# Performance work log

Hardware: AMD Instinct MI355X
Metric: run time of the kernel (lower is better)

Reference implementation:

```python
"""Hybrid bidirectional encoder block (1 layer), parallel head groups (Hymba-style).

Inputs:
  x          (BATCH, SEQ, D_MODEL)          residual stream
  norm_w     (D_MODEL,)                     pre-RMSNorm gain
  w_in       (D_MODEL, IN_WIDTH)            single combined input projection
  q_norm_w   (N_ATTN_HEADS, HEAD_DIM)       per-head query RMSNorm gains
  k_norm_w   (N_ATTN_HEADS, HEAD_DIM)       per-head key RMSNorm gains
  w_fourier  (N_FOURIER_GROUPS, HEAD_DIM, HEAD_DIM) per-group linear map after the 2-D DFT
  w_out      (MIX_WIDTH, D_MODEL)           single output projection
Output:
  y          (BATCH, SEQ, D_MODEL)

Layer: y = x + W_out [ silu(g_f) * Fourier(u_f) ; silu(g_a) * DilatedMix(q,k,v) ]
where (u_f, g_f, q, k, v, g_a) are column partitions of RMSNorm(x) @ W_in.
"""
import jax, jax.numpy as jnp
from jax import lax
import numpy as np

D_MODEL = 1024
BATCH = 8
SEQ = 8192
DEPTH = 1

HEAD_DIM = 64
MIX_WIDTH = D_MODEL
FOURIER_WIDTH = MIX_WIDTH // 2
ATTN_WIDTH = MIX_WIDTH - FOURIER_WIDTH
N_FOURIER_GROUPS = FOURIER_WIDTH // HEAD_DIM
N_SLOTS = ATTN_WIDTH // HEAD_DIM
DILATED_CONFIGS = ((128, 1), (512, 4), (2048, 16))
N_CFG = len(DILATED_CONFIGS)
N_ATTN_HEADS = N_SLOTS * N_CFG
QKV_WIDTH = N_ATTN_HEADS * HEAD_DIM
IN_WIDTH = 2 * FOURIER_WIDTH + 3 * QKV_WIDTH + ATTN_WIDTH
SPLIT_POINTS = tuple(int(p) for p in np.cumsum([FOURIER_WIDTH, FOURIER_WIDTH, QKV_WIDTH, QKV_WIDTH, QKV_WIDTH]))
NORM_EPS = 1e-6
MASK_VALUE = -1e30


def alibi_slopes(n):
    return 2.0 ** (-8.0 * jnp.arange(1, n + 1, dtype=jnp.float32) / n)


def rms_norm(t, w):
    t32 = t.astype(jnp.float32)
    return t32 * lax.rsqrt(jnp.mean(t32 * t32, axis=-1, keepdims=True) + NORM_EPS) * w.astype(jnp.float32)


def dilated_window_attention(q, k, v, window, dilation, slopes):
    """Bidirectional dilated sliding-window attention with ALiBi.

    Query t attends to keys t + j*dilation, |j| <= window / (2*dilation).
    Keys are gathered by stride: the sequence is split into `dilation` residue
    classes; inside each class the pattern is a contiguous band of radius R,
    evaluated with 3 neighbouring key blocks per query block of size R.
    q, k, v: (B, S, H, DH) float32 (q already normed and scaled).
    Returns out (B, S, H, DH) and log softmax denominator lse (B, S, H).
    """
    B, S, H, DH = q.shape
    radius = window // (2 * dilation)
    blk = radius
    L = S // dilation
    N = B * dilation
    nb = -(-L // blk)
    Lp = nb * blk

    def to_sub(t):
        return t.reshape(B, L, dilation, H, DH).transpose(0, 2, 1, 3, 4).reshape(N, L, H, DH)

    qs, ks, vs = to_sub(q), to_sub(k), to_sub(v)
    qb = jnp.pad(qs, ((0, 0), (0, Lp - L), (0, 0), (0, 0))).reshape(N, nb, blk, H, DH)
    pad_kv = ((0, 0), (blk, Lp - L + blk), (0, 0), (0, 0))
    kp = jnp.pad(ks, pad_kv).reshape(N, nb + 2, blk, H, DH)
    vp = jnp.pad(vs, pad_kv).reshape(N, nb + 2, blk, H, DH)
    kb = jnp.concatenate([kp[:, :-2], kp[:, 1:-1], kp[:, 2:]], axis=2)
    vb = jnp.concatenate([vp[:, :-2], vp[:, 1:-1], vp[:, 2:]], axis=2)

    scores = jnp.einsum('nbqhd,nbkhd->nbhqk', qb, kb)
    a = jnp.arange(blk)[:, None]
    c = jnp.arange(3 * blk)[None, :]
    rel = c - blk - a
    key_pos = jnp.arange(nb)[:, None, None] * blk - blk + c[None]
    valid = (jnp.abs(rel)[None] <= radius) & (key_pos >= 0) & (key_pos < L)
    dist = (jnp.abs(rel) * dilation).astype(jnp.float32)
    bias = -slopes[:, None, None] * dist[None]
    scores = jnp.where(valid[None, :, None], scores + bias[None, None], MASK_VALUE)

    m = jnp.max(scores, axis=-1, keepdims=True)
    p = jnp.exp(scores - m)
    s = jnp.sum(p, axis=-1, keepdims=True)
    o = jnp.einsum('nbhqk,nbkhd->nbqhd', p / s, vb)
    lse = (m + jnp.log(s))[..., 0].transpose(0, 1, 3, 2)

    o = o.reshape(N, Lp, H, DH)[:, :L].reshape(B, dilation, L, H, DH).transpose(0, 2, 1, 3, 4).reshape(B, S, H, DH)
    lse = lse.reshape(N, Lp, H)[:, :L].reshape(B, dilation, L, H).transpose(0, 2, 1, 3).reshape(B, S, H)
    return o, lse


def setup_inputs(seed: int = 0) -> dict:
    key = jax.random.key(seed)
    ks = jax.random.split(key, 7)
    x = jax.random.normal(ks[0], (BATCH, SEQ, D_MODEL), jnp.float32)
    norm_w = 1.0 + 0.02 * jax.random.normal(ks[1], (D_MODEL,), jnp.float32)
    w_in = jax.random.normal(ks[2], (D_MODEL, IN_WIDTH), jnp.float32) * D_MODEL ** -0.5
    q_norm_w = 1.0 + 0.02 * jax.random.normal(ks[3], (N_ATTN_HEADS, HEAD_DIM), jnp.float32)
    k_norm_w = 1.0 + 0.02 * jax.random.normal(ks[4], (N_ATTN_HEADS, HEAD_DIM), jnp.float32)
    w_fourier = jax.random.normal(ks[5], (N_FOURIER_GROUPS, HEAD_DIM, HEAD_DIM), jnp.float32) * HEAD_DIM ** -0.5
    w_out = jax.random.normal(ks[6], (MIX_WIDTH, D_MODEL), jnp.float32) * MIX_WIDTH ** -0.5
    return {"x": x, "norm_w": norm_w, "w_in": w_in, "q_norm_w": q_norm_w,
            "k_norm_w": k_norm_w, "w_fourier": w_fourier, "w_out": w_out}


def reference(x, norm_w, w_in, q_norm_w, k_norm_w, w_fourier, w_out):
    B, S, _ = x.shape
    slopes = alibi_slopes(N_SLOTS)
    h = x.astype(jnp.float32)
    for _layer in range(DEPTH):
        hn = rms_norm(h, norm_w)
        proj = hn @ w_in.astype(jnp.float32)
        u_f, g_f, q, k, v, g_a = jnp.split(proj, SPLIT_POINTS, axis=-1)

        u_f = u_f.reshape(B, S, N_FOURIER_GROUPS, HEAD_DIM)
        f = jnp.fft.fft2(u_f, axes=(1, 3), norm="ortho").real.astype(jnp.float32)
        f = jnp.einsum('bsgc,gcd->bsgd', f, w_fourier.astype(jnp.float32)).reshape(B, S, FOURIER_WIDTH)
        y_f = f * jax.nn.silu(g_f)

        q = rms_norm(q.reshape(B, S, N_ATTN_HEADS, HEAD_DIM), q_norm_w) * HEAD_DIM ** -0.5
        k = rms_norm(k.reshape(B, S, N_ATTN_HEADS, HEAD_DIM), k_norm_w)
        v = v.reshape(B, S, N_ATTN_HEADS, HEAD_DIM)
        outs, lses = [], []
        for c, (window, dilation) in enumerate(DILATED_CONFIGS):
            sl = slice(c * N_SLOTS, (c + 1) * N_SLOTS)
            o_c, lse_c = dilated_window_attention(q[:, :, sl], k[:, :, sl], v[:, :, sl], window, dilation, slopes)
            outs.append(o_c)
            lses.append(lse_c)
        alpha = jax.nn.softmax(jnp.stack(lses, axis=0), axis=0)
        o = jnp.sum(alpha[..., None] * jnp.stack(outs, axis=0), axis=0).reshape(B, S, ATTN_WIDTH)
        y_a = o * jax.nn.silu(g_a)

        mixed = jnp.concatenate([y_f, y_a], axis=-1) @ w_out.astype(jnp.float32)
        h = h + mixed
    return h.astype(x.dtype)
```

## Files before the change

kernel.hip:

```cpp
#include <hip/hip_runtime.h>
#include <hip/hip_cooperative_groups.h>
#include <cstdio>
#include <cstdint>
namespace cg = cooperative_groups;
namespace pg8 {
#define PG8_LAS __attribute__((address_space(3)))
typedef unsigned short bf16_t;
typedef short bf16x8 __attribute__((ext_vector_type(8)));
typedef float f32x4 __attribute__((ext_vector_type(4)));
typedef unsigned u32x4 __attribute__((ext_vector_type(4)));
constexpr int BM = 256, BK = 64, HALF = 128, HTB = HALF * BK * 2  , STAGE_BYTES = 8 * HTB, NXCD = 8, WGM = 8;

__host__ __device__ __forceinline__ int lds_byte(int r, int c) { const int st = (r >> 4) * 2 + (c >> 5), rr = r & 15, cc = c & 31, ob = rr * 64 + cc * 2; return st * 1024 + (ob ^ (((ob >> 9) & 1) << 5)); }
__host__ __device__ __forceinline__ void stage_rc(int b, int& R, int& C) { const int st = b / 1024, sb = b % 1024, swz = sb ^ (((sb >> 9) & 1) << 5); R = (st >> 1) * 16 + swz / 64; C = (st & 1) * 32 + (swz % 64) / 2; }
__host__ __device__ __forceinline__ int perm32(int rho) { const int n = rho >> 4, i = rho & 15; return 8 * (i >> 2) + 4 * n + (i & 3); }

struct Unit { int pm, pn; };
struct Gemm { const bf16_t* A; const bf16_t* Bt; int M, N, K; };

struct StaticOrder {
    int nM, nN, nwg, G, c, rep;
    __host__ __device__ void init(int M, int N, int G_, int c_, int rep_ = 1) { nM = M / BM; nN = N / BM; nwg = nM * nN; G = G_; c = c_; rep = rep_; }
    __host__ __device__ bool next(int i, Unit& u) const {
        const int per = (nwg + G - 1) / G; if (i >= per * rep) return false; const long L = (long)(i % per) * G + c; if (L >= nwg) return false;
// ... 60 lines not shown
        PG8_STAGE(PG8_SB(1, 0), cB + kstep, voffB); PG8_STAGE(PG8_SA(1, 0), cA + kstep, voffA); PG8_STAGE(PG8_SB(1, 1), cB + hstepB + kstep, voffB);
        PG8_WAIT_V(6); PG8_BAR;
    }
    for (;;) {
        const bool has_next = S.next(ui + 1, nxt);
        const char* nA = has_next ? (const char*)g.A + (size_t)nxt.pm * tstep : cA; const char* nB = has_next ? (const char*)g.Bt + (size_t)nxt.pn * tstep : cB;
        for (int t = 0; t < nt; t += 2) {
            const bool last = (t == nt - 2);
            const char* a1 = cA + (size_t)(t + 1) * kstep;
            const char* a2 = last ? nA : cA + (size_t)(t + 2) * kstep; const char* b2 = last ? nB : cB + (size_t)(t + 2) * kstep;
            const char* a3 = a2 + kstep; const char* b3 = b2 + kstep;
            if (last && has_next) S.a_ready(nxt);
            if constexpr (SP2) {
            PG8_LDB(B0, 0, 0); PG8_LDB(B1, 0, 1); PG8_SCHED; PG8_LDA(At, 0, 0); PG8_STAGE(PG8_SA(1, 1), a1 + hstep, voffA);
            PG8_WAIT_V(8); PG8_WAIT_L(0); PG8_BAR; PG8_MMA(0, 0, At, B0); PG8_MMA(0, 1, At, B1); PG8_BAR; PG8_SCHED;
            PG8_LDA(At, 0, 1); PG8_STAGE(PG8_SB(0, 0), b2, voffB); PG8_STAGE(PG8_SB(0, 1), b2 + hstepB, voffB); PG8_STAGE(PG8_SA(0, 0), a2, voffA);
            PG8_WAIT_V(8); PG8_WAIT_L(0); PG8_BAR; PG8_MMA(1, 0, At, B0); PG8_MMA(1, 1, At, B1); PG8_BAR; PG8_SCHED;
            PG8_LDB(B0, 1, 0); PG8_LDB(B1, 1, 1); PG8_SCHED; PG8_LDA(At, 1, 0); PG8_STAGE(PG8_SA(0, 1), a2 + hstep, voffA);
            PG8_WAIT_V(8); PG8_WAIT_L(0); PG8_BAR; PG8_MMA(0, 0, At, B0); PG8_MMA(0, 1, At, B1); PG8_BAR; PG8_SCHED;
            PG8_LDA(At, 1, 1); PG8_STAGE(PG8_SB(1, 0), b3, voffB); PG8_STAGE(PG8_SB(1, 1), b3 + hstepB, voffB); PG8_STAGE(PG8_SA(1, 0), a3, voffA);
            PG8_WAIT_V(8); PG8_WAIT_L(0); PG8_BAR; PG8_MMA(1, 0, At, B0); PG8_MMA(1, 1, At, B1); PG8_BAR; PG8_SCHED;
            } else {
            PG8_LDB(B0, 0, 0); PG8_SCHED; PG8_LDA(At, 0, 0); PG8_STAGE(PG8_SA(1, 1), a1 + hstep, voffA);
            PG8_WAIT_L(8); PG8_BAR; PG8_WAIT_L(0); PG8_MMA(0, 0, At, B0); PG8_BAR; PG8_SCHED;
            PG8_LDB(B1, 0, 1); PG8_STAGE(PG8_SB(0, 0), b2, voffB);
            PG8_BAR; PG8_WAIT_L(0); PG8_MMA(0, 1, At, B1); PG8_BAR;
            PG8_LDA(At, 0, 1); PG8_STAGE(PG8_SA(0, 0), a2, voffA);
            PG8_BAR; PG8_WAIT_L(0); PG8_MMA(1, 0, At, B0); PG8_BAR; PG8_SCHED;
            PG8_STAGE(PG8_SB(0, 1), b2 + hstepB, voffB);
            PG8_WAIT_V(6); PG8_BAR; PG8_MMA(1, 1, At, B1); PG8_BAR;
            PG8_LDB(B0, 1, 0); PG8_SCHED; PG8_LDA(At, 1, 0); PG8_STAGE(PG8_SA(0, 1), a2 + hstep, voffA);
            PG8_WAIT_L(8); PG8_BAR; PG8_WAIT_L(0); PG8_MMA(0, 0, At, B0); PG8_BAR; PG8_SCHED;
            PG8_LDB(B1, 1, 1); PG8_STAGE(PG8_SB(1, 0), b3, voffB);
            PG8_BAR; PG8_WAIT_L(0); PG8_MMA(0, 1, At, B1); PG8_BAR;
            PG8_LDA(At, 1, 1); PG8_STAGE(PG8_SA(1, 0), a3, voffA);
            PG8_BAR; PG8_WAIT_L(0); PG8_MMA(1, 0, At, B0); PG8_BAR; PG8_SCHED;
            PG8_STAGE(PG8_SB(1, 1), b3 + hstepB, voffB);
            PG8_WAIT_V(6); PG8_BAR; PG8_MMA(1, 1, At, B1); PG8_BAR;
            }
        }
        if constexpr (ALIGN_EPI) { if (wr == 0) PG8_BAR; }
        if constexpr (!Epi::AFTER_DRAIN) { E(acc, cur, wr, wc, fr, fq); S.done(cur); }
        if (!has_next) break;
#pragma unroll
        for (int a = 0; a < 2; ++a)
#pragma unroll
            for (int b = 0; b < 2; ++b)
#pragma unroll
                for (int m = 0; m < 4; ++m)
#pragma unroll
                    for (int n = 0; n < 2; ++n) acc[a][b][m][n] = (f32x4){0.f, 0.f, 0.f, 0.f};
        cur = nxt; cA = nA; cB = nB; ++ui;
        if constexpr (ALIGN_EPI) { if (wr == 1) PG8_BAR; }
    }
    PG8_WAIT_V(0);
    if constexpr (!ALIGN_EPI) { if (wr == 0) PG8_BAR; }
    PG8_BAR;
    if constexpr (Epi::AFTER_DRAIN) { E.fused(acc, cur, wr, wc, fr, fq, lds, wid, lane); S.done(cur); }
#undef PG8_SA
#undef PG8_SB
#undef PG8_STAGE
#undef PG8_LDA
#undef PG8_LDB
#undef PG8_MMA
#undef PG8_WAIT_V
#undef PG8_WAIT_L
#undef PG8_BAR
#undef PG8_SCHED
}
}
#define LAS __attribute__((address_space(3)))
typedef unsigned short bf16_t;
typedef short bf16x8 __attribute__((ext_vector_type(8)));
typedef short s16x4 __attribute__((ext_vector_type(4)));
typedef short v4i16_t __attribute__((ext_vector_type(4)));
typedef float f32x4 __attribute__((ext_vector_type(4)));
typedef float f32x16 __attribute__((ext_vector_type(16)));
typedef unsigned u32x4 __attribute__((ext_vector_type(4)));
typedef unsigned u32x2 __attribute__((ext_vector_type(2)));

constexpr int SEQ = 8192, DM = 1024, MTOK = 65536, NIN = 6144, QKVW = 1536;
constexpr size_t WS_WT = 0, WS_WOT = 13631488, WS_RS = 15728640, WS_LSE = 15990784, WS_BAR = 23068672, WS_GMT = 24117248, WS_XB = 33554432, WS_Z = 167772160, WS_G = 301989888,
                 WS_Q = 436207616, WS_K = 637534208, WS_V = 838860800, WS_END = 1040187392;
constexpr int LDS_BYTES = 162816;
constexpr float LOG2E = 1.4426950408889634f;

__device__ __forceinline__ unsigned f2bf(float f) { unsigned u = __builtin_bit_cast(unsigned, f); return (u + 0x7fffu + ((u >> 16) & 1u)) >> 16; }
typedef float f32x2_t __attribute__((ext_vector_type(2))); typedef __bf16 bf16x2_t __attribute__((ext_vector_type(2)));
__device__ __forceinline__ unsigned pk2(float lo, float hi) { f32x2_t v = {lo, hi}; bf16x2_t b = __builtin_convertvector(v, bf16x2_t); return __builtin_bit_cast(unsigned, b); }
__device__ __forceinline__ float bflo(unsigned w) { return __builtin_bit_cast(float, w << 16); }
__device__ __forceinline__ float bfhi(unsigned w) { return __builtin_bit_cast(float, w & 0xffff0000u); }
__device__ __forceinline__ int crow(int r, int hi) { return (r & 3) + 8 * (r >> 2) + 4 * hi; }
__device__ __forceinline__ float wave_sum(float v) {
#pragma unroll
    for (int o = 1; o < 64; o <<= 1) v += __shfl_xor(v, o);
    return v;
}
__device__ __forceinline__ s16x4 trrd(LAS const unsigned char* p) { return __builtin_bit_cast(s16x4, __builtin_amdgcn_ds_read_tr16_b64_v4i16((LAS v4i16_t*)p)); }
__device__ __forceinline__ float silu_f(float v) { return v * __builtin_amdgcn_rcpf(1.f + __builtin_amdgcn_exp2f(-v * LOG2E)); }
#define LDS_WAIT() asm volatile("s_waitcnt lgkmcnt(0)" ::: "memory")
template <int CTRL> __device__ __forceinline__ unsigned dpp_mov(unsigned v) { return (unsigned)__builtin_amdgcn_update_dpp(0, (int)v, CTRL, 0xF, 0xF, true); }
template <int CTRL> __device__ __forceinline__ float dpp_movf(float v) { return __builtin_bit_cast(float, dpp_mov<CTRL>(__builtin_bit_cast(unsigned, v))); }

struct Args { const float *x, *norm_w, *w_in, *qw, *kw, *wf, *w_out; float* out; unsigned char* ws; };

__device__ __forceinline__ void transpose_item(const float* W, int ldw, int ncol0, bf16_t* WT, int row_off, const float* kscale, LAS float* scr, int kb, int nb, int lane) {
    const int k0 = 64 * kb, n0 = 32 * nb;
#pragma unroll 8
    for (int i = 0; i < 32; ++i) { const int kk = 2 * i + (lane >> 5); float v = W[(size_t)(k0 + kk) * ldw + ncol0 + n0 + (lane & 31)]; if (kscale) v *= kscale[k0 + kk]; scr[kk * 33 + (lane & 31)] = v; }
    LDS_WAIT();
    const int c = lane & 7;
#pragma unroll
    for (int j = 0; j < 4; ++j) { const int n = (lane >> 3) + 8 * j; const LAS float* s = scr + (8 * c) * 33 + n;
        u32x4 o; o.x = pk2(s[0 * 33], s[1 * 33]); o.y = pk2(s[2 * 33], s[3 * 33]); o.z = pk2(s[4 * 33], s[5 * 33]); o.w = pk2(s[6 * 33], s[7 * 33]);
        *(u32x4*)(WT + (size_t)(row_off + n0 + n) * 1024 + k0 + 8 * c) = o; }
    LDS_WAIT();
}
__device__ __forceinline__ void gmt_unit(const Args& a, LAS unsigned char* lds, int unit, int tid) {
    bf16_t* GmT = (bf16_t*)(a.ws + WS_GMT);
    LAS float* tab = (LAS float*)lds;
    if (tid < 64) { float sn, cs; sincospif((float)tid * (1.f / 32.f), &sn, &cs); tab[2 * tid] = cs; tab[2 * tid + 1] = sn; }
    __syncthreads();
    const int g = unit >> 2, d = 16 * (unit & 3) + (tid >> 5), c32 = tid & 31;
    float acc[4] = {0.f, 0.f, 0.f, 0.f};
    for (int l = 0; l < 64; ++l) { const float w = a.wf[(size_t)(g * 64 + l) * 64 + d];
#pragma unroll
        for (int e = 0; e < 4; ++e) { const int cc = c32 * 4 + e, c = cc & 63, idx = (l * c) & 63; acc[e] += w * (cc < 64 ? tab[2 * idx] : -tab[2 * idx + 1]); } }
#pragma unroll
    for (int e = 0; e < 4; ++e) GmT[(size_t)(g * 64 + d) * 128 + c32 * 4 + e] = (bf16_t)f2bf(acc[e] * 0.125f);
    __syncthreads();
}
__device__ __forceinline__ void phase0(const Args& a, LAS unsigned char* lds, int tid, int lane, int wave) {
    bf16_t* Wt = (bf16_t*)(a.ws + WS_WT); bf16_t* WoT = (bf16_t*)(a.ws + WS_WOT); bf16_t* xb = (bf16_t*)(a.ws + WS_XB);
    const int G = gridDim.x, bx = blockIdx.x;
    for (int u = bx; u < 32; u += G) gmt_unit(a, lds, u, tid);
    if (bx == G - 1 && wave < 3) {
        for (int hd = wave * 8; hd < wave * 8 + 8; ++hd) {
            float gqm = fabsf(a.qw[hd * 64 + lane]), gkm = fabsf(a.kw[hd * 64 + lane]);
#pragma unroll
            for (int o = 1; o < 64; o <<= 1) { gqm = fmaxf(gqm, __shfl_xor(gqm, o)); gkm = fmaxf(gkm, __shfl_xor(gkm, o)); }
            if (lane == 0) ((float*)(a.ws + WS_RS))[hd] = 8.08f * LOG2E * gqm * gkm;
        }
    }
    LAS float* scr = (LAS float*)(lds + 32768 + wave * 8448);
    const int gw = bx * 8 + wave, NGW = G * 8;
    constexpr int I_IN = 16 * 192, I_OUT = 16 * 32;
    for (int it = gw; it < I_IN + I_OUT; it += NGW) {
        if (it < I_IN) transpose_item(a.w_in, 6144, 0, Wt, 0, a.norm_w, scr, it / 192, it % 192, lane);
        else { const int r = it - I_IN; transpose_item(a.w_out, 1024, 0, WoT, 0, nullptr, scr, r / 32, r % 32, lane); }
    }
    for (int row = gw; row < MTOK; row += 2 * NGW) {
        const int row2 = row + NGW; const bool has2 = row2 < MTOK;
        const f32x4* xr = (const f32x4*)(a.x + (size_t)row * DM) + lane; const f32x4* xr2 = (const f32x4*)(a.x + (size_t)(has2 ? row2 : row) * DM) + lane;
        f32x4 v[4], v2[4]; float s = 0.f, s2 = 0.f;
#pragma unroll
        for (int j = 0; j < 4; ++j) { v[j] = __builtin_nontemporal_load(xr + 64 * j); v2[j] = __builtin_nontemporal_load(xr2 + 64 * j); }
#pragma unroll
        for (int j = 0; j < 4; ++j) { s += (v[j].x * v[j].x + v[j].y * v[j].y) + (v[j].z * v[j].z + v[j].w * v[j].w); s2 += (v2[j].x * v2[j].x + v2[j].y * v2[j].y) + (v2[j].z * v2[j].z + v2[j].w * v2[j].w); }
        s = wave_sum(s); s2 = wave_sum(s2);
        const float r = 1.0f / sqrtf(s * (1.f / DM) + 1e-6f), r2 = 1.0f / sqrtf(s2 * (1.f / DM) + 1e-6f);
        u32x2* o = (u32x2*)(xb + (size_t)row * DM) + lane;
#pragma unroll
        for (int j = 0; j < 4; ++j) { u32x2 w; w.x = pk2(v[j].x * r, v[j].y * r); w.y = pk2(v[j].z * r, v[j].w * r); o[64 * j] = w; }
        if (has2) { u32x2* o2 = (u32x2*)(xb + (size_t)row2 * DM) + lane;
#pragma unroll
            for (int j = 0; j < 4; ++j) { u32x2 w; w.x = pk2(v2[j].x * r2, v2[j].y * r2); w.y = pk2(v2[j].z * r2, v2[j].w * r2); o2[64 * j] = w; } }
    }
// ... 117 lines not shown
__device__ __forceinline__ void dft2_phase(const Args& a, LAS unsigned char* lds, int tid, int lane, int wave) {
    asm volatile("" : "+v"(tid), "+v"(lane));
    const bf16_t* Y = (const bf16_t*)(a.ws + WS_XB); const bf16_t* Gb = (const bf16_t*)(a.ws + WS_G); bf16_t* ym = (bf16_t*)(a.ws + WS_Z); const bf16_t* GmT = (const bf16_t*)(a.ws + WS_GMT);
    const int h = lane >> 5, l31 = lane & 31, ksub = wave >> 2, mh = (wave >> 1) & 1, nt = wave & 1;
    bf16x8 af[2][8];
#pragma unroll
    for (int z = 0; z < 2; ++z) { const int m = 64 * mh + 32 * z + l31, k2 = m & 63, imrow = m >> 6;
#pragma unroll
      for (int ks = 0; ks < 8; ++ks) { unsigned pw[4];
#pragma unroll
        for (int jj = 0; jj < 4; ++jj) { float vv[2];
#pragma unroll
            for (int e = 0; e < 2; ++e) { const int kk = 16 * ks + 8 * h + 2 * jj + e, ri = kk >> 6, s2 = kk & 63; float sn, cs; sincospif((float)((s2 * k2) & 63) * (1.f / 32.f), &sn, &cs);
                vv[e] = (imrow == 0 ? (ri == 0 ? cs : -sn) : (ri == 0 ? sn : cs)) * 0.125f; }
            pw[jj] = pk2(vv[0], vv[1]); }
        u32x4 t; t.x = pw[0]; t.y = pw[1]; t.z = pw[2]; t.w = pw[3]; af[z][ks] = __builtin_bit_cast(bf16x8, t); } }
    const int q = (lane & 15) >> 2, p = lane & 3, blk = (lane >> 4) & 1;
    LAS const unsigned char* rb = lds + (ksub * 128 + 8 * h + q) * TP + 32 * blk + 8 * p + nt * 64;
    LAS unsigned char* tt = lds + 49152;
    LAS float* ot = (LAS float*)(lds + 83968);
    const int mt2 = wave >> 1, nt2 = wave & 1;
    u32x4 ld[4];
#define DFT2_ISSUE(uu) do { const int dc_ = (uu) & 7, k1p_ = ((uu) >> 3) & 63, b_ = (uu) >> 9; \
        if (k1p_ == 0) { _Pragma("unroll") for (int z_ = 0; z_ < 2; ++z_) { const int ci_ = tid + 512 * z_; const size_t o_ = (size_t)(ci_ >> 3) * 512 + dc_ * 64 + (ci_ & 7) * 8; \
                ld[z_] = __builtin_nontemporal_load((const u32x4*)(Y + ((size_t)(b_ * 128) * 128) * 512 + o_)); ld[2 + z_] = __builtin_nontemporal_load((const u32x4*)(Y + ((size_t)(b_ * 128 + 64) * 128) * 512 + o_)); } } \
        else { const bf16_t* src_ = Y + ((size_t)(b_ * 128 + k1p_) * 128 + (tid >> 3)) * 512 + dc_ * 64 + (tid & 7) * 8; ld[0] = __builtin_nontemporal_load((const u32x4*)src_); ld[1] = __builtin_nontemporal_load((const u32x4*)(src_ + (size_t)64 * 512)); } } while (0)
    if ((int)blockIdx.x < 4096) DFT2_ISSUE((int)blockIdx.x);
    for (int u = blockIdx.x; u < 4096; u += gridDim.x) {
        const int dc = u & 7, k1p = (u >> 3) & 63, b = u >> 9;
        bf16x8 gf[8];
#pragma unroll
        for (int ks = 0; ks < 8; ++ks) gf[ks] = *(const bf16x8*)(GmT + (size_t)(dc * 64 + 32 * nt2 + l31) * 128 + 16 * ks + 8 * h);
        const int k1a = k1p, k1b = k1p == 0 ? 64 : 128 - k1p;
        const int tr_e = tid >> 2, qt_e = tid & 3; const size_t tok_e = (size_t)b * SEQ + ((tr_e >> 6) ? k1b : k1a) + 128 * (tr_e & 63);
        const u32x4 g0 = __builtin_nontemporal_load((const u32x4*)(Gb + tok_e * 1024 + dc * 64 + qt_e * 16)), g1 = __builtin_nontemporal_load((const u32x4*)(Gb + tok_e * 1024 + dc * 64 + qt_e * 16 + 8));
        if (k1p == 0) {
#pragma unroll
            for (int z = 0; z < 2; ++z) { const int ci = tid + 512 * z, row = ci >> 3, ch = ci & 7; *(LAS u32x4*)(lds + row * TP + ch * 16) = ld[z]; *(LAS u32x4*)(lds + (128 + row) * TP + ch * 16) = ld[2 + z]; }
        } else {
            const int s2 = tid >> 3, ch = tid & 7;
            const u32x4 yr = ld[0], yi = ld[1];
            float sn, cs; sincospif((float)s2 * (1.f / 32.f), &sn, &cs);
            u32x4 zr, zi;
#pragma unroll
            for (int e = 0; e < 4; ++e) { const float rl = bflo(yr[e]), rh = bfhi(yr[e]), il = bflo(yi[e]), ih = bfhi(yi[e]);
                zr[e] = pk2(rl * cs + il * sn, rh * cs + ih * sn); zi[e] = pk2(rl * sn - il * cs, rh * sn - ih * cs); }
            *(LAS u32x4*)(lds + s2 * TP + ch * 16) = yr; *(LAS u32x4*)(lds + (64 + s2) * TP + ch * 16) = yi;
            *(LAS u32x4*)(lds + (128 + s2) * TP + ch * 16) = zr; *(LAS u32x4*)(lds + (192 + s2) * TP + ch * 16) = zi;
        }
        __syncthreads();
        if (u + (int)gridDim.x < 4096) DFT2_ISSUE(u + (int)gridDim.x);
        f32x16 acc[2]; acc[0] = f32x16{}; acc[1] = f32x16{};
#pragma unroll
        for (int ks = 0; ks < 8; ++ks) { const s16x4 lo = trrd(rb + ks * 16 * TP), hi = trrd(rb + ks * 16 * TP + 4 * TP);
            const bf16x8 bfr = __builtin_shufflevector(lo, hi, 0, 1, 2, 3, 4, 5, 6, 7);
            acc[0] = __builtin_amdgcn_mfma_f32_32x32x16_bf16(af[0][ks], bfr, acc[0], 0, 0, 0);
            acc[1] = __builtin_amdgcn_mfma_f32_32x32x16_bf16(af[1][ks], bfr, acc[1], 0, 0, 0); }
#pragma unroll
        for (int z = 0; z < 2; ++z)
#pragma unroll
            for (int i = 0; i < 16; ++i) *(LAS bf16_t*)(tt + (ksub * 64 + 32 * z + crow(i, h)) * TTP + (mh * 64 + 32 * nt + l31) * 2) = (bf16_t)f2bf(acc[z][i]);
        __syncthreads();
        f32x16 o2 = f32x16{};
#pragma unroll
        for (int ks = 0; ks < 8; ++ks) { const bf16x8 tf = *(LAS const bf16x8*)(tt + (32 * mt2 + l31) * TTP + (16 * ks + 8 * h) * 2);
            o2 = __builtin_amdgcn_mfma_f32_32x32x16_bf16(tf, gf[ks], o2, 0, 0, 0); }
#pragma unroll
        for (int i = 0; i < 16; ++i) ot[(32 * mt2 + crow(i, h)) * 64 + 32 * nt2 + l31] = o2[i];
        __syncthreads();
        {
            const int tr = tid >> 2, qt = tid & 3, ks2 = tr >> 6, k2 = tr & 63;
            const size_t tok = (size_t)b * SEQ + (ks2 ? k1b : k1a) + 128 * k2;
            const LAS f32x4* op = (const LAS f32x4*)(ot + tr * 64 + qt * 16);
            const f32x4 v0 = op[0], v1 = op[1], v2 = op[2], v3 = op[3];
            u32x4 w0, w1;
            w0.x = pk2(v0.x * bflo(g0.x), v0.y * bfhi(g0.x)); w0.y = pk2(v0.z * bflo(g0.y), v0.w * bfhi(g0.y)); w0.z = pk2(v1.x * bflo(g0.z), v1.y * bfhi(g0.z)); w0.w = pk2(v1.z * bflo(g0.w), v1.w * bfhi(g0.w));
            w1.x = pk2(v2.x * bflo(g1.x), v2.y * bfhi(g1.x)); w1.y = pk2(v2.z * bflo(g1.y), v2.w * bfhi(g1.y)); w1.z = pk2(v3.x * bflo(g1.z), v3.y * bfhi(g1.z)); w1.w = pk2(v3.z * bflo(g1.w), v3.w * bfhi(g1.w));
            *(u32x4*)(ym + tok * 1024 + dc * 64 + qt * 16) = w0; *(u32x4*)(ym + tok * 1024 + dc * 64 + qt * 16 + 8) = w1;
        }
        __syncthreads();
    }
}

constexpr int KP = 144, VP = 192, KROWS = 384, LDS_VOFF = KROWS * KP, ATT_TBL = 161808;
struct AUnit { int b, hd, dil, L, r, i0; };
__device__ __forceinline__ AUnit attn_decode(int u) {
    AUnit w; const int blk32 = u & 31; w.hd = (u >> 5) % 24; w.b = u / 768;
    const int dsh = 2 * (w.hd >> 3), nbr = 32 >> dsh; w.dil = 1 << dsh; w.L = SEQ >> dsh; w.r = blk32 / nbr; w.i0 = (blk32 % nbr) * 256; return w;
}
__device__ __forceinline__ void attn_issue(const AUnit& w, const bf16_t* Qb, const bf16_t* Kb, const bf16_t* Vb, int tid, int wave, int lane, u32x4 (&kv)[6], u32x4 (&vv)[6]) {
    const int ch = tid & 7;
#pragma unroll
    for (int i = 0; i < 6; ++i) { const int row = (tid + 512 * i) >> 3; int pk = w.i0 - 64 + row; pk = pk < 0 ? 0 : (pk >= w.L ? w.L - 1 : pk);
        const size_t off = ((size_t)(w.b * 24 + w.hd) * SEQ + (size_t)(w.r * w.L + pk)) * 64 + ch * 8; kv[i] = *(const u32x4*)(Kb + off); vv[i] = *(const u32x4*)(Vb + off); }
}
__device__ __forceinline__ void attn_phase(const Args& a, LAS unsigned char* lds, int tid, int lane, int wave) {
    asm volatile("" : "+v"(tid), "+v"(lane));
    bf16_t* Qb = (bf16_t*)(a.ws + WS_Q); const bf16_t* Kb = (const bf16_t*)(a.ws + WS_K); const bf16_t* Vb = (const bf16_t*)(a.ws + WS_V); float* LSE = (float*)(a.ws + WS_LSE);
    const int h = lane >> 5, l31 = lane & 31;
    const int q = (lane & 15) >> 2, p = lane & 3, blk = (lane >> 4) & 1;
    int u = blockIdx.x;
    u32x4 kv[6], vv[6];
    if (u < 6144) { const AUnit w0 = attn_decode(u); attn_issue(w0, Qb, Kb, Vb, tid, wave, lane, kv, vv); }
    while (u < 6144) {
        const AUnit w = attn_decode(u);
        const int hd = w.hd, slot = hd & 7, L = w.L, i0 = w.i0;
        const float mb = ((const float*)(a.ws + WS_RS))[hd];
        const float bsl = __builtin_amdgcn_exp2f(-(float)(slot + 1)) * (float)w.dil * LOG2E;
        const int iq = i0 + 32 * wave + l31; const size_t tq = (size_t)w.b * SEQ + (size_t)iq * w.dil + w.r;
        bf16_t* qrow = Qb + ((size_t)(w.b * 24 + hd) * SEQ + (size_t)(w.r * L + iq)) * 64;
        u32x4 qv[4];
#pragma unroll
        for (int ks = 0; ks < 4; ++ks) qv[ks] = *(const u32x4*)(qrow + 16 * ks + 8 * h);
        {
            const int ch = tid & 7;
            const f32x4 g0 = *(const f32x4*)(a.kw + hd * 64 + ch * 8), g1 = *(const f32x4*)(a.kw + hd * 64 + ch * 8 + 4);
            if (tid < 191) { const int ar = tid < 95 ? 95 - tid : tid - 95; ((LAS float*)(lds + ATT_TBL))[tid] = ar <= 64 ? -bsl * (float)ar : -1.0e30f; }
#pragma unroll
            for (int i = 0; i < 6; ++i) { const int row = (tid + 512 * i) >> 3;
                if (ch == 0) { const int pkr = i0 - 64 + row; *(LAS float*)(lds + row * KP + 128) = (pkr >= 0 && pkr < L) ? -mb : -1.0e30f; }
                const float e0 = bflo(kv[i].x), e1 = bfhi(kv[i].x), e2 = bflo(kv[i].y), e3 = bfhi(kv[i].y), e4 = bflo(kv[i].z), e5 = bfhi(kv[i].z), e6 = bflo(kv[i].w), e7 = bfhi(kv[i].w);
                float ss = (e0 * e0 + e1 * e1) + (e2 * e2 + e3 * e3) + (e4 * e4 + e5 * e5) + (e6 * e6 + e7 * e7);
                ss += dpp_movf<0xB1>(ss); ss += dpp_movf<0x4E>(ss); ss += dpp_movf<0x141>(ss);
                const float rk = __builtin_amdgcn_rsqf(ss * (1.f / 64.f) + 1e-6f);
                u32x4 wv; wv.x = pk2(e0 * rk * g0.x, e1 * rk * g0.y); wv.y = pk2(e2 * rk * g0.z, e3 * rk * g0.w); wv.z = pk2(e4 * rk * g1.x, e5 * rk * g1.y); wv.w = pk2(e6 * rk * g1.z, e7 * rk * g1.w);
                *(LAS u32x4*)(lds + row * KP + ch * 16) = wv;
                *(LAS u32x4*)(lds + LDS_VOFF + row * VP + ch * 16) = vv[i];
                if (i & 1) __builtin_amdgcn_sched_barrier(0); }
        }
        bf16x8 qf[4];
        {
            float ss = 0.f;
#pragma unroll
            for (int ks = 0; ks < 4; ++ks)
#pragma unroll
                for (int e = 0; e < 4; ++e) { const float lo = bflo(qv[ks][e]), hi = bfhi(qv[ks][e]); ss += lo * lo + hi * hi; }
            ss += __shfl_xor(ss, 32);
            const float rq = 0.125f * LOG2E * __builtin_amdgcn_rsqf(ss * (1.f / 64.f) + 1e-6f);
#pragma unroll
            for (int ks = 0; ks < 4; ++ks) { const f32x4 g0 = *(const f32x4*)(a.qw + hd * 64 + 16 * ks + 8 * h), g1 = *(const f32x4*)(a.qw + hd * 64 + 16 * ks + 8 * h + 4); u32x4 wv;
                wv.x = pk2(bflo(qv[ks].x) * rq * g0.x, bfhi(qv[ks].x) * rq * g0.y); wv.y = pk2(bflo(qv[ks].y) * rq * g0.z, bfhi(qv[ks].y) * rq * g0.w);
                wv.z = pk2(bflo(qv[ks].z) * rq * g1.x, bfhi(qv[ks].z) * rq * g1.y); wv.w = pk2(bflo(qv[ks].w) * rq * g1.z, bfhi(qv[ks].w) * rq * g1.w);
                qf[ks] = __builtin_bit_cast(bf16x8, wv); }
        }
        __syncthreads();
        const int un = u + gridDim.x;
        if (un < 6144) { const AUnit wn = attn_decode(un); attn_issue(wn, Qb, Kb, Vb, tid, wave, lane, kv, vv); }
        int tl = 4 * h - l31; asm volatile("" : "+v"(tl));
        LAS const float* tb = (LAS const float*)(lds + ATT_TBL) + (31 + tl);
        LAS const unsigned char* ev = lds + (32 * wave + 4 * h) * KP + 128;
        float sum = 0.f;
        f32x16 o[2]; o[0] = f32x16{}; o[1] = f32x16{};
#pragma unroll
        for (int j = 0; j < 5; ++j) {
            f32x16 st;
#pragma unroll
            for (int i = 0; i < 16; ++i) st[i] = *(LAS const float*)(ev + (32 * j + (i & 3) + 8 * (i >> 2)) * KP);
            LAS const unsigned char* kp = lds + (32 * wave + 32 * j + l31) * KP + 16 * h;
#pragma unroll
            for (int ks = 0; ks < 4; ++ks) { const bf16x8 kf = *(LAS const bf16x8*)(kp + 32 * ks); st = __builtin_amdgcn_mfma_f32_32x32x16_bf16(kf, qf[ks], st, 0, 0, 0); }
#pragma unroll
            for (int i = 0; i < 16; ++i) { const float pe = __builtin_amdgcn_exp2f(st[i] + tb[32 * j + (i & 3) + 8 * (i >> 2)]); st[i] = pe; sum += pe; }
#pragma unroll
            for (int s2 = 0; s2 < 2; ++s2) { u32x4 pw; pw.x = pk2(st[8 * s2 + 0], st[8 * s2 + 1]); pw.y = pk2(st[8 * s2 + 2], st[8 * s2 + 3]); pw.z = pk2(st[8 * s2 + 4], st[8 * s2 + 5]); pw.w = pk2(st[8 * s2 + 6], st[8 * s2 + 7]);
                const bf16x8 pf = __builtin_bit_cast(bf16x8, pw);
                LAS const unsigned char* vp = lds + LDS_VOFF + (32 * wave + 32 * j + 16 * s2 + 4 * h + q) * VP + 32 * blk + 8 * p;
#pragma unroll
                for (int dt = 0; dt < 2; ++dt) { const s16x4 lo = trrd(vp + dt * 64), hi = trrd(vp + 8 * VP + dt * 64);
                    const bf16x8 vf = __builtin_shufflevector(lo, hi, 0, 1, 2, 3, 4, 5, 6, 7);
                    o[dt] = __builtin_amdgcn_mfma_f32_32x32x16_bf16(vf, pf, o[dt], 0, 0, 0); } }
            __builtin_amdgcn_sched_barrier(0);
        }
        sum += __shfl_xor(sum, 32);
        const float inv = __builtin_amdgcn_rcpf(sum);
        {
            LAS unsigned char* ost = lds + 129024 + wave * 4096;
#pragma unroll
            for (int dt = 0; dt < 2; ++dt)
#pragma unroll
                for (int ig = 0; ig < 4; ++ig) { u32x2 wv; wv.x = pk2(o[dt][4 * ig] * inv, o[dt][4 * ig + 1] * inv); wv.y = pk2(o[dt][4 * ig + 2] * inv, o[dt][4 * ig + 3] * inv);
                    const int p8 = 8 * dt + 2 * ig + h; *(LAS u32x2*)(ost + l31 * 128 + 8 * (p8 ^ (l31 & 15))) = wv; }
            asm volatile("s_waitcnt lgkmcnt(0)" ::: "memory");
            bf16_t* obase = qrow - l31 * 64;
#pragma unroll
            for (int it = 0; it < 4; ++it) { const int r = 8 * it + (lane >> 3), c16 = lane & 7;
                u32x4 v = *(LAS const u32x4*)(ost + r * 128 + 16 * (c16 ^ ((r & 15) >> 1)));
                if (r & 1) { const unsigned t0 = v.x, t1 = v.y; v.x = v.z; v.y = v.w; v.z = t0; v.w = t1; }
                *(u32x4*)(obase + (size_t)r * 64 + c16 * 8) = v; asm volatile("" ::: "memory"); }
        }
        if (h == 0) LSE[tq * 24 + hd] = mb + __builtin_amdgcn_logf(sum);
        __syncthreads();
        u = un;
    }
}
__device__ __forceinline__ void merge_phase(const Args& a, int lane, int wave) {
    asm volatile("" : "+v"(lane));
    const bf16_t* Ob = (const bf16_t*)(a.ws + WS_Q); const bf16_t* Gb = (const bf16_t*)(a.ws + WS_G); const float* LSE = (const float*)(a.ws + WS_LSE); bf16_t* ym = (bf16_t*)(a.ws + WS_Z);
    const int gw = blockIdx.x * 8 + wave, NGW = gridDim.x * 8, slot = lane >> 3;
    for (int tok0 = gw; tok0 < MTOK; tok0 += 2 * NGW) {
        u32x4 o0[2], o1[2], o2[2], g[2]; float l0[2], l1[2], l2[2];
#pragma unroll
        for (int z = 0; z < 2; ++z) { int tok = tok0 + z * NGW; tok = tok < MTOK ? tok : tok0;
            l0[z] = LSE[(size_t)tok * 24 + slot]; l1[z] = LSE[(size_t)tok * 24 + 8 + slot]; l2[z] = LSE[(size_t)tok * 24 + 16 + slot];
            const int b = tok >> 13, t = tok & (SEQ - 1), part = lane & 7;
            o0[z] = __builtin_nontemporal_load((const u32x4*)(Ob + ((size_t)(b * 24 + slot) * SEQ + t) * 64 + part * 8));
            o1[z] = __builtin_nontemporal_load((const u32x4*)(Ob + ((size_t)(b * 24 + 8 + slot) * SEQ + (t & 3) * 2048 + (t >> 2)) * 64 + part * 8));
            o2[z] = __builtin_nontemporal_load((const u32x4*)(Ob + ((size_t)(b * 24 + 16 + slot) * SEQ + (t & 15) * 512 + (t >> 4)) * 64 + part * 8));
            g[z] = __builtin_nontemporal_load((const u32x4*)(Gb + (size_t)tok * 1024 + 512 + lane * 8)); }
#pragma unroll
        for (int z = 0; z < 2; ++z) { const int tok = tok0 + z * NGW; if (tok >= MTOK) break;
            const float mx = fmaxf(l0[z], fmaxf(l1[z], l2[z]));
            float w0 = __builtin_amdgcn_exp2f(l0[z] - mx), w1 = __builtin_amdgcn_exp2f(l1[z] - mx), w2 = __builtin_amdgcn_exp2f(l2[z] - mx);
            const float inv = 1.0f / (w0 + w1 + w2); w0 *= inv; w1 *= inv; w2 *= inv;
            u32x4 w;
#pragma unroll
            for (int e = 0; e < 4; ++e) { const float lo = (bflo(o0[z][e]) * w0 + bflo(o1[z][e]) * w1 + bflo(o2[z][e]) * w2) * bflo(g[z][e]); const float hi = (bfhi(o0[z][e]) * w0 + bfhi(o1[z][e]) * w1 + bfhi(o2[z][e]) * w2) * bfhi(g[z][e]); w[e] = pk2(lo, hi); }
            *(u32x4*)(ym + (size_t)tok * 1024 + 512 + lane * 8) = w; }
    }
}

#define XB_TMO      128
#define XB_XCNT(j)  (256  + 64 * (j))
#define XB_XSUB(j)  (1280 + 64 * (j))
#define XB_XGEN(j)  (2304 + 64 * (j))
#define XB_TOP      3328
#define XB_TOPGEN   3392
#define XCD_BAR_WORDS 3456
#define XB_SPIN_CAP (1u << 18)

__device__ __forceinline__ unsigned xb_ld(unsigned* p)              { return __hip_atomic_load(p, __ATOMIC_RELAXED, __HIP_MEMORY_SCOPE_AGENT); }
__device__ __forceinline__ unsigned xb_add(unsigned* p, unsigned v) { return __hip_atomic_fetch_add(p, v, __ATOMIC_RELAXED, __HIP_MEMORY_SCOPE_AGENT); }
__device__ __forceinline__ unsigned xb_xcc_id() { return (unsigned)__builtin_amdgcn_s_getreg((3 << 11) | 20) & 0xFu; }
#define XB_SPIN(cond, bar) do { unsigned _sp = 0; while (cond) { __builtin_amdgcn_s_sleep(1); \
    if ((++_sp & 255u) == 0u) { if (xb_ld(&(bar)[XB_TMO])) break; if (_sp > XB_SPIN_CAP) { atomicAdd(&(bar)[XB_TMO], 1u); break; } } } } while (0)

struct XcdBarrier {
    unsigned* bar; unsigned x;
    volatile LAS unsigned* st;
};

__device__ __forceinline__ XcdBarrier xcd_barrier_post(unsigned* bar, volatile LAS unsigned* st) {
    XcdBarrier b; b.bar = bar; b.x = xb_xcc_id(); b.st = st;
    if (threadIdx.x == 0) (void)xb_add(&bar[XB_XCNT(b.x)], 1u);
    return b;
}
// ... 104 lines not shown
```

Baseline: 1.388 ms.

## Compute ALiBi bias and band mask in registers; reorder attention work units

Drops the LDS-resident ALiBi table and the per-key mask column. Bias and masking are now computed arithmetically in registers per score, with the accumulator initialised to -mb. Attention units are also remapped so that concurrently scheduled blocks process dilation-interleaved quarters, which changes which K/V rows are co-resident in cache. This removes LDS reads and table writes per tile in exchange for extra ALU work (fma, abs, compares) per score element. The 'edge' flag is computed but never used.

```diff
diff --git a/kernel.hip b/kernel.hip
--- a/kernel.hip
+++ b/kernel.hip
@@ -166,7 +166,7 @@
 constexpr int SEQ = 8192, DM = 1024, MTOK = 65536, NIN = 6144, QKVW = 1536;
 constexpr size_t WS_WT = 0, WS_WOT = 13631488, WS_RS = 15728640, WS_LSE = 15990784, WS_BAR = 23068672, WS_GMT = 24117248, WS_XB = 33554432, WS_Z = 167772160, WS_G = 301989888,
                  WS_Q = 436207616, WS_K = 637534208, WS_V = 838860800, WS_END = 1040187392;
-constexpr int LDS_BYTES = 162816;
+constexpr int LDS_BYTES = 161856;
 constexpr float LOG2E = 1.4426950408889634f;
 
 __device__ __forceinline__ unsigned f2bf(float f) { unsigned u = __builtin_bit_cast(unsigned, f); return (u + 0x7fffu + ((u >> 16) & 1u)) >> 16; }
@@ -450,17 +450,28 @@
     }
 }
 
-constexpr int KP = 144, VP = 192, KROWS = 384, LDS_VOFF = KROWS * KP, ATT_TBL = 161808;
+constexpr int KP = 144, VP = 192, KROWS = 384, LDS_VOFF = KROWS * KP;
 struct AUnit { int b, hd, dil, L, r, i0; };
-__device__ __forceinline__ AUnit attn_decode(int u) {
-    AUnit w; const int blk32 = u & 31; w.hd = (u >> 5) % 24; w.b = u / 768;
-    const int dsh = 2 * (w.hd >> 3), nbr = 32 >> dsh; w.dil = 1 << dsh; w.L = SEQ >> dsh; w.r = blk32 / nbr; w.i0 = (blk32 % nbr) * 256; return w;
+__device__ __forceinline__ AUnit attn_decode(int n) {
+    AUnit w; const int quarter = 3 - n / 1536, m = n % 1536, sub = m & 7; w.hd = (m >> 3) % 24; w.b = m / 192;
+    const int cfg = w.hd >> 3;
+    const int blk32 = cfg == 0 ? quarter * 8 + sub : (cfg == 1 ? (sub >> 1) * 8 + quarter * 2 + (sub & 1) : (((quarter & 1) * 8 + sub) * 2 + (quarter >> 1)));
+    const int dsh = 2 * cfg, nbr = 32 >> dsh; w.dil = 1 << dsh; w.L = SEQ >> dsh; w.r = blk32 / nbr; w.i0 = (blk32 % nbr) * 256; return w;
 }
 __device__ __forceinline__ void attn_issue(const AUnit& w, const bf16_t* Qb, const bf16_t* Kb, const bf16_t* Vb, int tid, int wave, int lane, u32x4 (&kv)[6], u32x4 (&vv)[6]) {
     const int ch = tid & 7;
 #pragma unroll
     for (int i = 0; i < 6; ++i) { const int row = (tid + 512 * i) >> 3; int pk = w.i0 - 64 + row; pk = pk < 0 ? 0 : (pk >= w.L ? w.L - 1 : pk);
         const size_t off = ((size_t)(w.b * 24 + w.hd) * SEQ + (size_t)(w.r * w.L + pk)) * 64 + ch * 8; kv[i] = *(const u32x4*)(Kb + off); vv[i] = *(const u32x4*)(Vb + off); }
+}
+__device__ __forceinline__ float attn_tile_exp(f32x16& st, int j, float tlf, float bsl, float rlo, float rhi) {
+    float sum = 0.f;
+#pragma unroll
+    for (int i = 0; i < 16; ++i) { const float tmp = (float)(32 * j - 64 + (i & 3) + 8 * (i >> 2)) + tlf;
+        float arg = __builtin_fmaf(-bsl, __builtin_fabsf(tmp), st[i]);
+        arg = (tmp >= rlo && tmp <= rhi) ? arg : -1.0e30f;
+        const float pe = __builtin_amdgcn_exp2f(arg); st[i] = pe; sum += pe; }
+    return sum;
 }
 __device__ __forceinline__ void attn_phase(const Args& a, LAS unsigned char* lds, int tid, int lane, int wave) {
     asm volatile("" : "+v"(tid), "+v"(lane));
@@ -473,8 +484,6 @@
     while (u < 6144) {
         const AUnit w = attn_decode(u);
         const int hd = w.hd, slot = hd & 7, L = w.L, i0 = w.i0;
-        const float mb = ((const float*)(a.ws + WS_RS))[hd];
-        const float bsl = __builtin_amdgcn_exp2f(-(float)(slot + 1)) * (float)w.dil * LOG2E;
         const int iq = i0 + 32 * wave + l31; const size_t tq = (size_t)w.b * SEQ + (size_t)iq * w.dil + w.r;
         bf16_t* qrow = Qb + ((size_t)(w.b * 24 + hd) * SEQ + (size_t)(w.r * L + iq)) * 64;
         u32x4 qv[4];
@@ -483,10 +492,8 @@
         {
             const int ch = tid & 7;
             const f32x4 g0 = *(const f32x4*)(a.kw + hd * 64 + ch * 8), g1 = *(const f32x4*)(a.kw + hd * 64 + ch * 8 + 4);
-            if (tid < 191) { const int ar = tid < 95 ? 95 - tid : tid - 95; ((LAS float*)(lds + ATT_TBL))[tid] = ar <= 64 ? -bsl * (float)ar : -1.0e30f; }
 #pragma unroll
             for (int i = 0; i < 6; ++i) { const int row = (tid + 512 * i) >> 3;
-                if (ch == 0) { const int pkr = i0 - 64 + row; *(LAS float*)(lds + row * KP + 128) = (pkr >= 0 && pkr < L) ? -mb : -1.0e30f; }
                 const float e0 = bflo(kv[i].x), e1 = bfhi(kv[i].x), e2 = bflo(kv[i].y), e3 = bfhi(kv[i].y), e4 = bflo(kv[i].z), e5 = bfhi(kv[i].z), e6 = bflo(kv[i].w), e7 = bfhi(kv[i].w);
                 float ss = (e0 * e0 + e1 * e1) + (e2 * e2 + e3 * e3) + (e4 * e4 + e5 * e5) + (e6 * e6 + e7 * e7);
                 ss += dpp_movf<0xB1>(ss); ss += dpp_movf<0x4E>(ss); ss += dpp_movf<0x141>(ss);
@@ -511,24 +518,28 @@
                 wv.z = pk2(bflo(qv[ks].z) * rq * g1.x, bfhi(qv[ks].z) * rq * g1.y); wv.w = pk2(bflo(qv[ks].w) * rq * g1.z, bfhi(qv[ks].w) * rq * g1.w);
                 qf[ks] = __builtin_bit_cast(bf16x8, wv); }
         }
+        const float mb = ((const float*)(a.ws + WS_RS))[hd];
         __syncthreads();
         const int un = u + gridDim.x;
         if (un < 6144) { const AUnit wn = attn_decode(un); attn_issue(wn, Qb, Kb, Vb, tid, wave, lane, kv, vv); }
+        const float bsl = __builtin_amdgcn_exp2f(-(float)(slot + 1)) * (float)w.dil * LOG2E;
         int tl = 4 * h - l31; asm volatile("" : "+v"(tl));
-        LAS const float* tb = (LAS const float*)(lds + ATT_TBL) + (31 + tl);
-        LAS const unsigned char* ev = lds + (32 * wave + 4 * h) * KP + 128;
+        const float tlf = (float)tl;
+        const int lo_i = -iq > -64 ? -iq : -64, hi_i = (L - 1 - iq) < 64 ? (L - 1 - iq) : 64;
+        const float rlo = (float)lo_i, rhi = (float)hi_i;
+        const int wq0 = i0 + 32 * wave;
+        const bool edge = (wq0 < 64) || (wq0 + 32 > L - 64);
         float sum = 0.f;
         f32x16 o[2]; o[0] = f32x16{}; o[1] = f32x16{};
 #pragma unroll
         for (int j = 0; j < 5; ++j) {
             f32x16 st;
 #pragma unroll
-            for (int i = 0; i < 16; ++i) st[i] = *(LAS const float*)(ev + (32 * j + (i & 3) + 8 * (i >> 2)) * KP);
+            for (int i = 0; i < 16; ++i) st[i] = -mb;
             LAS const unsigned char* kp = lds + (32 * wave + 32 * j + l31) * KP + 16 * h;
 #pragma unroll
             for (int ks = 0; ks < 4; ++ks) { const bf16x8 kf = *(LAS const bf16x8*)(kp + 32 * ks); st = __builtin_amdgcn_mfma_f32_32x32x16_bf16(kf, qf[ks], st, 0, 0, 0); }
-#pragma unroll
-            for (int i = 0; i < 16; ++i) { const float pe = __builtin_amdgcn_exp2f(st[i] + tb[32 * j + (i & 3) + 8 * (i >> 2)]); st[i] = pe; sum += pe; }
+            sum += attn_tile_exp(st, j, tlf, bsl, rlo, rhi);
 #pragma unroll
             for (int s2 = 0; s2 < 2; ++s2) { u32x4 pw; pw.x = pk2(st[8 * s2 + 0], st[8 * s2 + 1]); pw.y = pk2(st[8 * s2 + 2], st[8 * s2 + 3]); pw.z = pk2(st[8 * s2 + 4], st[8 * s2 + 5]); pw.w = pk2(st[8 * s2 + 6], st[8 * s2 + 7]);
                 const bf16x8 pf = __builtin_bit_cast(bf16x8, pw);
```

Measured after the change: 1.379 ms. No clear change (-0.6%).
